# Kernel optimization log

Measured on AMD Instinct MI355X. Metric: run time of the kernel, lower is better.

## Reference

```python
import math
import jax, jax.numpy as jnp
from jax import lax

D_MODEL = 2048
BATCH = 4
SEQ = 2048
DEPTH = 4

GDN_HEADS = 8
GDN_HEAD_DIM = 128
GDN_WIDTH = GDN_HEADS * GDN_HEAD_DIM
GDN_CONV = 4
GDN_CHUNK = 64
RWKV_HEAD_DIM = 64
RWKV_HEADS = 16
RWKV_WIDTH = RWKV_HEADS * RWKV_HEAD_DIM
RWKV_DECAY_LORA = 96
RWKV_ICLR_LORA = 96
RWKV_SHIFT_COLS = 3 * RWKV_WIDTH + RWKV_DECAY_LORA + RWKV_ICLR_LORA
RWKV_LN_EPS = 64e-5
S5_GROUP = 16
S5_WIDTH = 1024
S5_GROUPS = S5_WIDTH // S5_GROUP
S5_STATE = 64
N_BRANCH = 3
BRANCH_WIDTH = 1024
NORM_EPS = 1e-6

SPLIT_SIZES = (3 * GDN_WIDTH, GDN_WIDTH, GDN_HEADS, GDN_HEADS,
               RWKV_SHIFT_COLS, RWKV_WIDTH,
               S5_WIDTH, S5_WIDTH,
               N_BRANCH * D_MODEL)
IN_COLS = sum(SPLIT_SIZES)


def _split_cols(t, sizes):
    out, start = [], 0
    for s in sizes:
        out.append(t[..., start:start + s])
        start += s
    return out


def rms_norm(x, w, eps=NORM_EPS):
    xf = x.astype(jnp.float32)
    y = xf * lax.rsqrt(jnp.mean(xf * xf, axis=-1, keepdims=True) + eps)
    return (y * w.astype(jnp.float32)).astype(x.dtype)


def l2_normalize(x, eps=1e-6):
    return x * lax.rsqrt(jnp.sum(x * x, axis=-1, keepdims=True) + eps)


def causal_depthwise_conv(x, w):
    k_width, ch = w.shape
    return lax.conv_general_dilated(x, w[:, None, :].astype(x.dtype), window_strides=(1,),
                                    padding=[(k_width - 1, 0)],
                                    dimension_numbers=('NWC', 'WIO', 'NWC'),
                                    feature_group_count=ch)


def _to_chunks(t, n):
    bsz, _, h = t.shape[:3]
    t = t.reshape((bsz, n, GDN_CHUNK, h) + t.shape[3:])
    return t.transpose((1, 0, 3, 2) + tuple(range(4, t.ndim)))


def gated_delta_rule_chunked(q, k, v, beta, g):
    bsz, seq, h, dk = q.shape
    dv = v.shape[-1]
    n = seq // GDN_CHUNK
    q, k, v, beta, g = (_to_chunks(t, n) for t in (q, k, v, beta, g))
    g_cum = jnp.cumsum(g, axis=-1)
    idx = jnp.arange(GDN_CHUNK)
    strict = idx[:, None] > idx[None, :]
    incl = idx[:, None] >= idx[None, :]
    diff = g_cum[..., :, None] - g_cum[..., None, :]
    decay_strict = jnp.exp(jnp.where(strict, diff, -jnp.inf))
    decay_incl = jnp.exp(jnp.where(incl, diff, -jnp.inf))
    k_beta = k * beta[..., None]
    lower = jnp.einsum('nbhcd,nbhsd->nbhcs', k_beta, k) * decay_strict
    eye = jnp.eye(GDN_CHUNK, dtype=q.dtype)
    t_mat = lax.linalg.triangular_solve(eye + lower, jnp.broadcast_to(eye, lower.shape),
                                        left_side=True, lower=True)
    u = jnp.einsum('nbhcs,nbhse->nbhce', t_mat, v * beta[..., None])
    w = jnp.einsum('nbhcs,nbhsd->nbhcd', t_mat, k_beta * jnp.exp(g_cum)[..., None])
    attn = jnp.einsum('nbhcd,nbhsd->nbhcs', q, k) * decay_incl
    q_dec = q * jnp.exp(g_cum)[..., None]
    g_last = g_cum[..., -1]
    k_dec = k * jnp.exp(g_last[..., None] - g_cum)[..., None]

    def step(state, xs):
        q_i, k_i, u_i, w_i, a_i, gl_i = xs
        v_new = u_i - jnp.einsum('bhcd,bhde->bhce', w_i, state)
        o_i = (jnp.einsum('bhcd,bhde->bhce', q_i, state)
               + jnp.einsum('bhcs,bhse->bhce', a_i, v_new))
        state = state * jnp.exp(gl_i)[..., None, None] + jnp.einsum('bhcd,bhce->bhde', k_i, v_new)
        return state, o_i

    s0 = jnp.zeros((bsz, h, dk, dv), jnp.float32)
    _, o = lax.scan(step, s0, (q_dec, k_dec, u, w, attn, g_last))
    return o.transpose(1, 0, 3, 2, 4).reshape(bsz, seq, h, dv)


def gdn_branch(qkv, z, b_logit, a_logit, conv_w, a_log, dt_bias, norm_w):
    bsz, seq, _ = qkv.shape
    qkv = jax.nn.silu(causal_depthwise_conv(qkv, conv_w)).astype(jnp.float32)
    q, k, v = jnp.split(qkv, 3, axis=-1)
    hs = (bsz, seq, GDN_HEADS, GDN_HEAD_DIM)
    q = l2_normalize(q.reshape(hs)) * (GDN_HEAD_DIM ** -0.5)
    k = l2_normalize(k.reshape(hs))
    v = v.reshape(hs)
    beta = jax.nn.sigmoid(b_logit.astype(jnp.float32))
    g = -jnp.exp(a_log.astype(jnp.float32)) * jax.nn.softplus(
        a_logit.astype(jnp.float32) + dt_bias.astype(jnp.float32))
    o = gated_delta_rule_chunked(q, k, v, beta, g)
    o = rms_norm(o, norm_w) * jax.nn.silu(z.astype(jnp.float32).reshape(hs))
    return o.reshape(bsz, seq, GDN_WIDTH)


def rwkv7_scan(r, w, k, v, kk, a):
    bsz, seq, h, n = r.shape

    def step(state, xs):
        r_t, w_t, k_t, v_t, kk_t, a_t = xs
        sa = jnp.einsum('bhvk,bhk->bhv', state, -kk_t)
        state = (state * w_t[:, :, None, :] + sa[..., None] * (kk_t * a_t)[:, :, None, :]
                 + v_t[..., None] * k_t[:, :, None, :])
        return state, jnp.einsum('bhvk,bhk->bhv', state, r_t)

    xs = tuple(t.transpose(1, 0, 2, 3) for t in (r, w, k, v, kk, a))
    s0 = jnp.zeros((bsz, h, n, n), jnp.float32)
    _, y = lax.scan(step, s0, xs)
    return y.transpose(1, 0, 2, 3)


def rwkv7_branch(feat, z, mu, w0, w_up, a0, a_up, k_k, k_a, r_k, lnx_w, lnx_b):
    bsz, seq, _ = feat.shape
    f32 = jnp.float32
    feat = feat.astype(f32)
    prev = jnp.pad(feat[:, :-1], ((0, 0), (1, 0), (0, 0)))
    feat = feat + (prev - feat) * mu.astype(f32)
    r, k, v, wl, al = _split_cols(feat, (RWKV_WIDTH,) * 3 + (RWKV_DECAY_LORA, RWKV_ICLR_LORA))
    w_pre = w0.astype(f32) + jnp.tanh(wl) @ w_up.astype(f32)
    decay = jnp.exp(-jnp.exp(-jax.nn.softplus(-w_pre) - 0.5))
    a = jax.nn.sigmoid(a0.astype(f32) + al @ a_up.astype(f32))
    hs = (bsz, seq, RWKV_HEADS, RWKV_HEAD_DIM)
    kk = l2_normalize((k * k_k.astype(f32)).reshape(hs))
    k = k * (1.0 + (a - 1.0) * k_a.astype(f32))
    r, k, v, a, decay = (t.reshape(hs) for t in (r, k, v, a, decay))
    y = rwkv7_scan(r, decay, k, v, kk, a)
    mean = jnp.mean(y, axis=-1, keepdims=True)
    var = jnp.mean(jnp.square(y - mean), axis=-1, keepdims=True)
    y = ((y - mean) * lax.rsqrt(var + RWKV_LN_EPS) * lnx_w.astype(f32).reshape(RWKV_HEADS, RWKV_HEAD_DIM)
         + lnx_b.astype(f32).reshape(RWKV_HEADS, RWKV_HEAD_DIM))
    y = y + jnp.sum(r * k * r_k.astype(f32), axis=-1, keepdims=True) * v
    y = y * jax.nn.silu(z.astype(f32).reshape(hs))
    return y.reshape(bsz, seq, RWKV_WIDTH)


def s5_branch(u, z, a_re, a_im, log_dt, b_re, b_im, c_re, c_im, d_skip, glu_w, glu_b):
    bsz, seq, _ = u.shape
    f32 = jnp.float32
    u = u.astype(f32)
    ug = u.reshape(bsz, seq, S5_GROUPS, S5_GROUP)
    a_re, a_im, b_re, b_im, c_re, c_im = (t.astype(f32) for t in (a_re, a_im, b_re, b_im, c_re, c_im))
    dt = jnp.exp(log_dt.astype(f32))[:, None]
    mag = jnp.exp(a_re * dt)
    ab_re, ab_im = mag * jnp.cos(a_im * dt), mag * jnp.sin(a_im * dt)
    den = a_re * a_re + a_im * a_im
    coef_re = ((ab_re - 1.0) * a_re + ab_im * a_im) / den
    coef_im = (ab_im * a_re - (ab_re - 1.0) * a_im) / den
    bb_re = coef_re[..., None] * b_re - coef_im[..., None] * b_im
    bb_im = coef_re[..., None] * b_im + coef_im[..., None] * b_re
    bu_re = jnp.einsum('gpc,blgc->blgp', bb_re, ug)
    bu_im = jnp.einsum('gpc,blgc->blgp', bb_im, ug)
    shp = (1, seq, S5_GROUPS, S5_STATE)
    a_re_t = jnp.broadcast_to(ab_re, shp)
    a_im_t = jnp.broadcast_to(ab_im, shp)

    def combine(e1, e2):
        a1r, a1i, b1r, b1i = e1
        a2r, a2i, b2r, b2i = e2
        return (a1r * a2r - a1i * a2i, a1r * a2i + a1i * a2r,
                a2r * b1r - a2i * b1i + b2r, a2r * b1i + a2i * b1r + b2i)

    _, _, s_re, s_im = lax.associative_scan(combine, (a_re_t, a_im_t, bu_re, bu_im), axis=1)
    y = jnp.einsum('gcp,blgp->blgc', c_re, s_re) - jnp.einsum('gcp,blgp->blgc', c_im, s_im)
    y = y.reshape(bsz, seq, S5_WIDTH) + d_skip.astype(f32) * u
    y = jax.nn.gelu(y)
    y = y * jax.nn.sigmoid(y @ glu_w.astype(f32) + glu_b.astype(f32))
    return y * jax.nn.silu(z.astype(f32))


def setup_inputs(seed: int = 0) -> dict:
    key = jax.random.key(seed)
    ks = iter(jax.random.split(key, 40))
    f32 = jnp.float32

    def nrm(shape, s):
        return s * jax.random.normal(next(ks), shape, f32)

    def unif(shape, lo, hi):
        return jax.random.uniform(next(ks), shape, f32, lo, hi)

    gdn_dt = jnp.exp(unif((DEPTH, GDN_HEADS), math.log(1e-3), math.log(1e-1)))
    return {
        "x": nrm((BATCH, SEQ, D_MODEL), 1.0),
        "norm_w": 1.0 + nrm((DEPTH, D_MODEL), 0.02),
        "w_in": nrm((DEPTH, D_MODEL, IN_COLS), D_MODEL ** -0.5),
        "gdn_conv_w": nrm((DEPTH, GDN_CONV, 3 * GDN_WIDTH), GDN_CONV ** -0.5),
        "gdn_a_log": jnp.log(unif((DEPTH, GDN_HEADS), 1.0, 16.0)),
        "gdn_dt_bias": jnp.log(jnp.expm1(gdn_dt)),
        "gdn_norm_w": 1.0 + nrm((DEPTH, GDN_HEAD_DIM), 0.02),
        "rwkv_mu": unif((DEPTH, RWKV_SHIFT_COLS), 0.0, 1.0),
        "rwkv_w0": unif((DEPTH, RWKV_WIDTH), -6.5, -1.5),
        "rwkv_w_up": nrm((DEPTH, RWKV_DECAY_LORA, RWKV_WIDTH), 0.5 * RWKV_DECAY_LORA ** -0.5),
        "rwkv_a0": nrm((DEPTH, RWKV_WIDTH), 0.1),
        "rwkv_a_up": nrm((DEPTH, RWKV_ICLR_LORA, RWKV_WIDTH), 0.5 * RWKV_ICLR_LORA ** -0.5),
        "rwkv_k_k": 0.85 + nrm((DEPTH, RWKV_WIDTH), 0.05),
        "rwkv_k_a": 1.0 + nrm((DEPTH, RWKV_WIDTH), 0.05),
        "rwkv_r_k": nrm((DEPTH, RWKV_HEADS, RWKV_HEAD_DIM), 0.1),
        "rwkv_lnx_w": 1.0 + nrm((DEPTH, RWKV_WIDTH), 0.02),
        "rwkv_lnx_b": nrm((DEPTH, RWKV_WIDTH), 0.02),
        "s5_a_re": -0.5 + nrm((DEPTH, S5_GROUPS, S5_STATE), 0.01),
        "s5_a_im": jnp.pi * jnp.arange(S5_STATE, dtype=f32)[None, None, :] + nrm((DEPTH, S5_GROUPS, S5_STATE), 0.01),
        "s5_log_dt": unif((DEPTH, S5_GROUPS), math.log(1e-3), math.log(1e-1)),
        "s5_b_re": nrm((DEPTH, S5_GROUPS, S5_STATE, S5_GROUP), (2 * S5_GROUP) ** -0.5),
        "s5_b_im": nrm((DEPTH, S5_GROUPS, S5_STATE, S5_GROUP), (2 * S5_GROUP) ** -0.5),
        "s5_c_re": nrm((DEPTH, S5_GROUPS, S5_GROUP, S5_STATE), (2 * S5_STATE) ** -0.5),
        "s5_c_im": nrm((DEPTH, S5_GROUPS, S5_GROUP, S5_STATE), (2 * S5_STATE) ** -0.5),
        "s5_d": nrm((DEPTH, S5_WIDTH), 1.0),
        "s5_glu_w": nrm((DEPTH, S5_WIDTH, S5_WIDTH), S5_WIDTH ** -0.5),
        "s5_glu_b": nrm((DEPTH, S5_WIDTH), 0.02),
# ... rest of the reference not shown
```

## Files before the change

kernel.hip:

```cpp
#include <hip/hip_runtime.h>
#include <hip/hip_cooperative_groups.h>
#include <cstdio>
#include <cstdint>
namespace cg = cooperative_groups;
namespace pg8 {
#define PG8_LAS __attribute__((address_space(3)))
typedef unsigned short bf16_t;
typedef short bf16x8 __attribute__((ext_vector_type(8)));
typedef float f32x4 __attribute__((ext_vector_type(4)));
typedef unsigned u32x4 __attribute__((ext_vector_type(4)));
constexpr int BM = 256, BK = 64, HALF = 128, HTB = HALF * BK * 2  , STAGE_BYTES = 8 * HTB, NXCD = 8, WGM = 8;

__host__ __device__ __forceinline__ int lds_byte(int r, int c) { const int st = (r >> 4) * 2 + (c >> 5), rr = r & 15, cc = c & 31, ob = rr * 64 + cc * 2; return st * 1024 + (ob ^ (((ob >> 9) & 1) << 5)); }
__host__ __device__ __forceinline__ void stage_rc(int b, int& R, int& C) { const int st = b / 1024, sb = b % 1024, swz = sb ^ (((sb >> 9) & 1) << 5); R = (st >> 1) * 16 + swz / 64; C = (st & 1) * 32 + (swz % 64) / 2; }
__host__ __device__ __forceinline__ int perm32(int rho) { const int n = rho >> 4, i = rho & 15; return 8 * (i >> 2) + 4 * n + (i & 3); }

struct Unit { int pm, pn; };
struct Gemm { const bf16_t* A; const bf16_t* Bt; int M, N, K, ld; };

struct StaticOrder {
    int nM, nN, nwg, G, c;
    __host__ __device__ void init(int M, int N, int G_, int c_) { nM = M / BM; nN = N / BM; nwg = nM * nN; G = G_; c = c_; }
    __host__ __device__ bool next(int i, Unit& u) const {
        const long L = (long)i * G + c; if (L >= nwg) return false;
// ... 131 lines not shown
            PG8_STAGE(PG8_SB(1, 1), b3 + hstep, voffB);
            PG8_WAIT_V(6); PG8_BAR; PG8_MMA(1, 1, At, B1); PG8_BAR;
            }
        }
        if constexpr (ALIGN_EPI) { if (wr == 0) PG8_BAR; }
        if constexpr (!Epi::AFTER_DRAIN) { E(acc, cur, wr, wc, fr, fq); S.done(cur); }
        if (!has_next) break;
#pragma unroll
        for (int a = 0; a < 2; ++a)
#pragma unroll
            for (int b = 0; b < 2; ++b)
#pragma unroll
                for (int m = 0; m < 4; ++m)
#pragma unroll
                    for (int n = 0; n < 2; ++n) acc[a][b][m][n] = (f32x4){0.f, 0.f, 0.f, 0.f};
        cur = nxt; cA = nA; cB = nB; ++ui;
        if constexpr (ALIGN_EPI) { if (wr == 1) PG8_BAR; }
    }
    PG8_WAIT_V(0);
    if constexpr (!ALIGN_EPI) { if (wr == 0) PG8_BAR; }
    PG8_BAR;
    if constexpr (Epi::AFTER_DRAIN) { E.fused(acc, cur, wr, wc, fr, fq, lds, wid, lane); S.done(cur); }
#undef PG8_SA
#undef PG8_SB
#undef PG8_STAGE
#undef PG8_LDA
#undef PG8_LDB
#undef PG8_MMA
#undef PG8_WAIT_V
#undef PG8_WAIT_L
#undef PG8_BAR
#undef PG8_SCHED
}
}

#define GAS __attribute__((address_space(1)))
#define LAS __attribute__((address_space(3)))
typedef unsigned short bf16;
typedef unsigned u32x4 __attribute__((ext_vector_type(4)));
typedef unsigned u32x2 __attribute__((ext_vector_type(2)));
typedef float f32x4 __attribute__((ext_vector_type(4)));
typedef float f32x2 __attribute__((ext_vector_type(2)));
typedef short bf16x8_t __attribute__((ext_vector_type(8)));

constexpr int NBATCH = 4, SEQ = 2048, TOK = NBATCH * SEQ, DM = 2048, DEPTH = 4;
constexpr int NIN = 16592, NINP = 16640;
constexpr int C_GQKV = 0, C_GZ = 3072, C_GB = 4096, C_GA = 4104, C_RF = 4112, C_RZ = 7376, C_SU = 8400, C_SZ = 9424, C_GATE = 10448;
constexpr int NWAVES = 8, NTHREADS = 512;
constexpr int LDS_BYTES = 147456;
constexpr int PH_PER_LAYER = 6, NPHASES = 2 + DEPTH * PH_PER_LAYER;

constexpr size_t MiB = 1u << 20;
constexpr size_t WS_WIN = 0, WS_WGLU = 260 * MiB, WS_WBR = 268 * MiB, WS_WOUT = 316 * MiB, WS_XN = 348 * MiB, WS_PROJ = 380 * MiB;
constexpr size_t WS_GQ = 640 * MiB, WS_GK = 672 * MiB, WS_GV = 704 * MiB, WS_GEG = 736 * MiB, WS_GBE = 737 * MiB, WS_GO = 738 * MiB;
constexpr size_t WS_RR = 770 * MiB, WS_RW = 802 * MiB, WS_RK = 834 * MiB, WS_RV = 866 * MiB, WS_RKK = 898 * MiB, WS_RKA = 930 * MiB, WS_RBON = 962 * MiB, WS_RY = 963 * MiB;
constexpr size_t WS_SY = 995 * MiB, WS_OBR = 1011 * MiB, WS_ACCF = 1059 * MiB, WS_MRG = 1123 * MiB, WS_CTL = 1155 * MiB, WS_LORA = 1156 * MiB, WS_END = 1158 * MiB;
constexpr size_t CTL_SS = 65536, CTL_ZERO_BYTES = CTL_SS + (size_t)DEPTH * TOK * 8;
constexpr int MISC_OFF = 147392;
static_assert((size_t)DEPTH * NINP * DM * 2 == 260 * MiB && (size_t)TOK * NINP * 2 == 260 * MiB, "ws map");

__device__ __forceinline__ unsigned f2bf(float f) { unsigned u = __builtin_bit_cast(unsigned, f); return (u + 0x7fffu + ((u >> 16) & 1u)) >> 16; }
__device__ __forceinline__ unsigned pk2(float lo, float hi) { unsigned r; asm("v_cvt_pk_bf16_f32 %0, %1, %2" : "=v"(r) : "v"(lo), "v"(hi)); return r; }
__device__ __forceinline__ float bflo(unsigned w) { return __builtin_bit_cast(float, w << 16); }
__device__ __forceinline__ float bfhi(unsigned w) { return __builtin_bit_cast(float, w & 0xffff0000u); }
__device__ __forceinline__ float bf1(bf16 h) { return __builtin_bit_cast(float, (unsigned)h << 16); }
__device__ __forceinline__ float sigmoidf_(float x) { return __builtin_amdgcn_rcpf(1.f + __expf(-x)); }
__device__ __forceinline__ float siluf_(float x) { return x * __builtin_amdgcn_rcpf(1.f + __expf(-x)); }
__device__ __forceinline__ float softplusf_(float x) { return x > 20.f ? x : log1pf(expf(x)); }
__device__ __forceinline__ float gelu_tanh(float y) { const float t = 0.7978845608028654f * (y + 0.044715f * y * y * y); const float th = 1.f - 2.f * __builtin_amdgcn_rcpf(1.f + __expf(2.f * t)); return 0.5f * y * (1.f + th); }
template <int CTRL> __device__ __forceinline__ float dppf(float v) { return __builtin_bit_cast(float, __builtin_amdgcn_update_dpp(0, __builtin_bit_cast(int, v), CTRL, 0xF, 0xF, true)); }
__device__ __forceinline__ float allred8(float v) { v += dppf<0xB1>(v); v += dppf<0x4E>(v); v += dppf<0x141>(v); return v; }
__device__ __forceinline__ float allred16(float v) { v = allred8(v); v += dppf<0x140>(v); return v; }
__device__ __forceinline__ float wave_sum(float v) {
#pragma unroll
    for (int o = 1; o < 64; o <<= 1) v += __shfl_xor(v, o);
    return v;
}
__device__ __forceinline__ void unpack8(const u32x4 w, float (&f)[8]) { f[0] = bflo(w.x); f[1] = bfhi(w.x); f[2] = bflo(w.y); f[3] = bfhi(w.y); f[4] = bflo(w.z); f[5] = bfhi(w.z); f[6] = bflo(w.w); f[7] = bfhi(w.w); }
__device__ __forceinline__ u32x4 pack8(const float (&f)[8]) { u32x4 w; w.x = pk2(f[0], f[1]); w.y = pk2(f[2], f[3]); w.z = pk2(f[4], f[5]); w.w = pk2(f[6], f[7]); return w; }

namespace pg8 {
struct EpiGlu {
    static constexpr bool PERM = true, AFTER_DRAIN = false;
    const bf16* Y1; const bf16* PROJ; const float* bias; bf16* O;
    __device__ __forceinline__ void operator()(const f32x4 (&acc)[2][2][4][2], const Unit& u, int wr, int wc, int fr, int fq) const {
        int row0 = u.pm * BM + wr * 64 + fr, col0 = u.pn * BM + wc * 32 + 8 * fq;
        asm volatile("" : "+v"(row0), "+v"(col0));
        f32x4 bb[2][2];
#pragma unroll
        for (int bj = 0; bj < 2; ++bj) { bb[bj][0] = *(const f32x4*)(bias + col0 + bj * HALF); bb[bj][1] = *(const f32x4*)(bias + col0 + bj * HALF + 4); }
        u32x4 yc = *(const u32x4*)(Y1 + (size_t)row0 * 1024 + col0), zc = *(const u32x4*)(PROJ + (size_t)row0 * NINP + C_SZ + col0);
#pragma unroll
        for (int it = 0; it < 16; ++it) {
            const int bj = it >> 3, ai = (it >> 2) & 1, m = it & 3;
            const size_t row = (size_t)(row0 + ai * HALF + m * 16); const int col = col0 + bj * HALF;
            u32x4 yn = yc, zn = zc;
            if (it + 1 < 16) { const int nb = (it + 1) >> 3, na = ((it + 1) >> 2) & 1, nm = (it + 1) & 3; const size_t nrow = (size_t)(row0 + na * HALF + nm * 16); const int ncol = col0 + nb * HALF;
                yn = *(const u32x4*)(Y1 + nrow * 1024 + ncol); zn = *(const u32x4*)(PROJ + nrow * NINP + C_SZ + ncol); }
            float y[8], z[8], o[8]; unpack8(yc, y); unpack8(zc, z);
            const f32x4 v0 = acc[ai][bj][m][0] + bb[bj][0], v1 = acc[ai][bj][m][1] + bb[bj][1];
            const float a[8] = {v0[0], v0[1], v0[2], v0[3], v1[0], v1[1], v1[2], v1[3]};
#pragma unroll
            for (int e = 0; e < 8; ++e) o[e] = y[e] * sigmoidf_(a[e]) * siluf_(z[e]);
            *(u32x4*)(O + row * 1024 + col) = pack8(o);
            yc = yn; zc = zn;
            asm volatile("" ::: "memory");
        }
// ... 174 lines not shown
    for (int i = 0; i < 16; ++i) v[i] = nv ? *(const f32x4*)(W + (size_t)(k0 + 4 * i + kr) * N + n0 + nq) : (f32x4){0.f, 0.f, 0.f, 0.f};
#pragma unroll
    for (int i = 0; i < 16; ++i) { LAS float* d = scr + (4 * i + kr) * 65 + nq; d[0] = v[i].x; d[1] = v[i].y; d[2] = v[i].z; d[3] = v[i].w; }
    asm volatile("s_waitcnt lgkmcnt(0)" ::: "memory");
    const int c = lane & 7;
#pragma unroll
    for (int j = 0; j < 8; ++j) { const int nn = (lane >> 3) + 8 * j; const LAS float* s = scr + (8 * c) * 65 + nn;
        u32x4 o; o.x = pk2(s[0 * 65], s[1 * 65]); o.y = pk2(s[2 * 65], s[3 * 65]); o.z = pk2(s[4 * 65], s[5 * 65]); o.w = pk2(s[6 * 65], s[7 * 65]);
        *(u32x4*)(WT + (size_t)(n0 + nn) * K + k0 + 8 * c) = o; }
    asm volatile("s_waitcnt lgkmcnt(0)" ::: "memory");
}

__device__ __forceinline__ void rms_row(const float* xrow, const float* w, bf16* obf, unsigned long long* ss, float* of32, int lane) {
    f32x4 v[8]; float s = 0.f;
#pragma unroll
    for (int j = 0; j < 8; ++j) { v[j] = *(const f32x4*)(xrow + 4 * lane + 256 * j); s += (v[j].x * v[j].x + v[j].y * v[j].y) + (v[j].z * v[j].z + v[j].w * v[j].w); }
    s = wave_sum(s);
    const float r = obf ? 1.f : 1.f / sqrtf(s * (1.f / DM) + 1e-6f);
#pragma unroll
    for (int j = 0; j < 8; ++j) { const f32x4 ww = *(const f32x4*)(w + 4 * lane + 256 * j); const f32x4 o = v[j] * r * ww;
        if (obf) { u32x2 p; p.x = pk2(o.x, o.y); p.y = pk2(o.z, o.w); *(u32x2*)(obf + 4 * lane + 256 * j) = p; }
        else *(f32x4*)(of32 + 4 * lane + 256 * j) = o; }
    if (obf && lane == 0) *ss = (unsigned long long)(s * 65536.f + 0.5f);
}

__device__ __forceinline__ void phase0(const Ctx& F, const Args& a) {
    LAS float* scr = (LAS float*)(F.lds + F.wave * 16640);
    constexpr int I_IN = 32 * 260, I_GLU = 16 * 16, I_BR = 16 * 32, I_OUT = 32 * 32, IL = I_IN + I_GLU + 3 * I_BR + I_OUT;
    bf16* WIN = (bf16*)(F.ws + WS_WIN); bf16* WGLU = (bf16*)(F.ws + WS_WGLU); bf16* WBR = (bf16*)(F.ws + WS_WBR); bf16* WOUT = (bf16*)(F.ws + WS_WOUT);
    for (int it = F.gw; it < DEPTH * IL; it += F.NGW) {
        const int l = it / IL; int r = it - l * IL;
        if (r < I_IN) { transpose_item(a.in[2] + (size_t)l * DM * NIN, DM, NIN, WIN + (size_t)l * NINP * DM, scr, r / 260, r % 260, F.lane); continue; } r -= I_IN;
        if (r < I_GLU) { transpose_item(a.in[25] + (size_t)l * 1024 * 1024, 1024, 1024, WGLU + (size_t)l * 1024 * 1024, scr, r / 16, r % 16, F.lane); continue; } r -= I_GLU;
        if (r < 3 * I_BR) { const int br = r / I_BR, r2 = r - br * I_BR;
            transpose_item(a.in[28] + (size_t)(l * 3 + br) * 1024 * DM, 1024, DM, WBR + (size_t)(l * 3 + br) * DM * 1024, scr, r2 / 32, r2 % 32, F.lane); continue; } r -= 3 * I_BR;
        transpose_item(a.in[29] + (size_t)l * DM * DM, DM, DM, WOUT + (size_t)l * DM * DM, scr, r / 32, r % 32, F.lane);
    }
    bf16* XN = (bf16*)(F.ws + WS_XN);
    {
        bf16* LT = (bf16*)(F.ws + WS_LORA);
        for (int it = F.gw * 64 + F.lane; it < DEPTH * 2 * 1024 * 12; it += F.NGW * 64) {
            const int kg = it % 12, n = (it / 12) & 1023, lw = it / (12 * 1024), l = lw >> 1, which = lw & 1;
            const float* src = (which ? a.in[11] : a.in[9]) + (size_t)l * 96 * 1024 + (size_t)(8 * kg) * 1024 + n;
            u32x4 o; o.x = pk2(src[0], src[1024]); o.y = pk2(src[2048], src[3072]); o.z = pk2(src[4096], src[5120]); o.w = pk2(src[6144], src[7168]);
            *(u32x4*)(LT + ((size_t)lw * 1024 + n) * 96 + 8 * kg) = o;
        }
    }
    unsigned long long* SS0 = (unsigned long long*)(F.ws + WS_CTL + CTL_SS);
    for (int m = F.gw; m < TOK; m += F.NGW) rms_row(a.in[0] + (size_t)m * DM, a.in[1], XN + (size_t)m * DM, SS0 + m, nullptr, F.lane);
}

__device__ __forceinline__ void prep_gdn(const Ctx& F, const Args& a, int l) {
    const bf16* PROJ = (const bf16*)(F.ws + WS_PROJ);
    float* GQ = (float*)(F.ws + WS_GQ); float* GK = (float*)(F.ws + WS_GK); float* GV = (float*)(F.ws + WS_GV); float* GEG = (float*)(F.ws + WS_GEG); float* GBE = (float*)(F.ws + WS_GBE);
    const float* cw = a.in[3] + (size_t)l * 4 * 3072;
    for (int it = F.gw; it < 2048; it += F.NGW) {
        const int h = it & 7, ch = (it >> 3) & 63, b = it >> 9;
        const int t0 = ch * 32; const int c = 2 * F.lane;
        float w[3][4][2], hist[3][3][2];
#pragma unroll
        for (int p = 0; p < 3; ++p)
#pragma unroll
            for (int j = 0; j < 4; ++j) { const f32x2 ww = *(const f32x2*)(cw + j * 3072 + p * 1024 + h * 128 + c); w[p][j][0] = ww.x; w[p][j][1] = ww.y; }
#pragma unroll
        for (int p = 0; p < 3; ++p)
#pragma unroll
            for (int j = 0; j < 3; ++j) { const int t = t0 - 3 + j; unsigned x = 0u;
                if (t >= 0) x = *(const unsigned*)(PROJ + (size_t)(b * SEQ + t) * NINP + C_GQKV + p * 1024 + h * 128 + c);
                hist[p][j][0] = bflo(x); hist[p][j][1] = bfhi(x); }
        const float alog = a.in[4][l * 8 + h], dtb = a.in[5][l * 8 + h]; const float aexp = expf(alog);
        unsigned raw[3][32];
#pragma unroll
        for (int tt = 0; tt < 32; ++tt)
#pragma unroll
            for (int p = 0; p < 3; ++p) raw[p][tt] = *(const unsigned*)(PROJ + (size_t)(b * SEQ + t0 + tt) * NINP + C_GQKV + p * 1024 + h * 128 + c);
#pragma unroll
        for (int tt = 0; tt < 32; ++tt) {
            const size_t tok = (size_t)(b * SEQ + t0 + tt);
            float o[3][2];
#pragma unroll
            for (int p = 0; p < 3; ++p) {
                const unsigned x = raw[p][tt];
                const float x0 = bflo(x), x1 = bfhi(x);
                const float y0 = w[p][0][0] * hist[p][0][0] + w[p][1][0] * hist[p][1][0] + w[p][2][0] * hist[p][2][0] + w[p][3][0] * x0;
                const float y1 = w[p][0][1] * hist[p][0][1] + w[p][1][1] * hist[p][1][1] + w[p][2][1] * hist[p][2][1] + w[p][3][1] * x1;
                hist[p][0][0] = hist[p][1][0]; hist[p][1][0] = hist[p][2][0]; hist[p][2][0] = x0;
                hist[p][0][1] = hist[p][1][1]; hist[p][1][1] = hist[p][2][1]; hist[p][2][1] = x1;
                o[p][0] = siluf_(y0); o[p][1] = siluf_(y1);
            }
            const float sq = wave_sum(o[0][0] * o[0][0] + o[0][1] * o[0][1]), sk = wave_sum(o[1][0] * o[1][0] + o[1][1] * o[1][1]);
            const float rq = 0.08838834764831845f * rsqrtf(sq + 1e-6f), rk = rsqrtf(sk + 1e-6f);
            const size_t off = tok * 1024 + h * 128 + c;
            *(unsigned*)((bf16*)GQ + off) = pk2(o[0][0] * rq, o[0][1] * rq);
            *(unsigned*)((bf16*)GK + off) = pk2(o[1][0] * rk, o[1][1] * rk);
            *(unsigned*)((bf16*)GV + off) = pk2(o[2][0], o[2][1]);
            if (F.lane == 0) {
                const float bl = bf1(PROJ[tok * NINP + C_GB + h]), al = bf1(PROJ[tok * NINP + C_GA + h]);
                GBE[tok * 8 + h] = sigmoidf_(bl);
                GEG[tok * 8 + h] = expf(-aexp * softplusf_(al + dtb));
            }
        }
    }
}

__device__ __forceinline__ float mix2(unsigned c, unsigned p, float mu0, float mu1, float& o1) {
    const float c0 = bflo(c), c1 = bfhi(c), p0 = bflo(p), p1 = bfhi(p);
    o1 = c1 + (p1 - c1) * mu1; return c0 + (p0 - c0) * mu0;
}
__device__ __forceinline__ void prep_rwkv(const Ctx& F, const Args& a, int l) {
    const bf16* PROJ = (const bf16*)(F.ws + WS_PROJ);
    float* RR = (float*)(F.ws + WS_RR); float* RW = (float*)(F.ws + WS_RW); float* RK = (float*)(F.ws + WS_RK); float* RV = (float*)(F.ws + WS_RV);
    float* RKK = (float*)(F.ws + WS_RKK); float* RKA = (float*)(F.ws + WS_RKA); float* RBON = (float*)(F.ws + WS_RBON);
    const float* mu = a.in[7] + (size_t)l * 3264; const float* w0 = a.in[8] + l * 1024; const float* wup = a.in[9] + (size_t)l * 96 * 1024;
    const float* a0 = a.in[10] + l * 1024; const float* aup = a.in[11] + (size_t)l * 96 * 1024; const float* kk_ = a.in[12] + l * 1024; const float* ka_ = a.in[13] + l * 1024; const float* rk_ = a.in[14] + l * 1024;
    constexpr int AROW = 104;
    LAS bf16* A1 = (LAS bf16*)F.lds; LAS bf16* A2 = A1 + 16 * AROW;
    LAS float* LW = (LAS float*)(F.lds + 8192); LAS float* LA = LW + 16 * 1024;
    const bf16* LTw = (const bf16*)(F.ws + WS_LORA) + (size_t)(2 * l) * 1024 * 96; const bf16* LTa = LTw + 1024 * 96;
    const int j = F.tid, c = 2 * j;
    const f32x2 mur = *(const f32x2*)(mu + c), muk = *(const f32x2*)(mu + 1024 + c), muv = *(const f32x2*)(mu + 2048 + c);
    const f32x2 w0v = *(const f32x2*)(w0 + c), a0v = *(const f32x2*)(a0 + c), kkv = *(const f32x2*)(kk_ + c), kav = *(const f32x2*)(ka_ + c), rkv = *(const f32x2*)(rk_ + c);
    for (int tile = F.vcu; tile < TOK / 16; tile += F.G) {
        __syncthreads();
        for (int e = F.tid; e < 16 * 192; e += NTHREADS) {
            const int tl = e / 192, i = e - tl * 192; const size_t tok = (size_t)tile * 16 + tl;
            const float cur = bf1(PROJ[tok * NINP + C_RF + 3072 + i]);
            const float prv = (tok & (SEQ - 1)) ? bf1(PROJ[(tok - 1) * NINP + C_RF + 3072 + i]) : 0.f;
            const float m = cur + (prv - cur) * mu[3072 + i];
            if (i < 96) A1[tl * AROW + i] = (bf16)f2bf(tanhf(m)); else A2[tl * AROW + i - 96] = (bf16)f2bf(m);
        }
        __syncthreads();
        {
            const int row = F.lane & 15, quad = F.lane >> 4;
            bf16x8_t fw[3], fa[3];
#pragma unroll
            for (int ks = 0; ks < 3; ++ks) { fw[ks] = *(const LAS bf16x8_t*)(A1 + row * AROW + 32 * ks + 8 * quad); fa[ks] = *(const LAS bf16x8_t*)(A2 + row * AROW + 32 * ks + 8 * quad); }
#pragma unroll 2
            for (int nt = 0; nt < 8; ++nt) {
                const int n = 128 * F.wave + 16 * nt + row;
                f32x4 aw = {0.f, 0.f, 0.f, 0.f}, aa = {0.f, 0.f, 0.f, 0.f};
#pragma unroll
                for (int ks = 0; ks < 3; ++ks) {
                    const bf16x8_t bw = *(const bf16x8_t*)(LTw + (size_t)n * 96 + 32 * ks + 8 * quad), ba = *(const bf16x8_t*)(LTa + (size_t)n * 96 + 32 * ks + 8 * quad);
                    aw = __builtin_amdgcn_mfma_f32_16x16x32_bf16(fw[ks], bw, aw, 0, 0, 0); aa = __builtin_amdgcn_mfma_f32_16x16x32_bf16(fa[ks], ba, aa, 0, 0, 0);
                    asm volatile("" :: "v"(bw), "v"(ba));
                }
#pragma unroll
                for (int r = 0; r < 4; ++r) { LW[(4 * quad + r) * 1024 + n] = aw[r]; LA[(4 * quad + r) * 1024 + n] = aa[r]; }
            }
        }
        __syncthreads();
        unsigned rw[17][3];
#pragma unroll
        for (int tl = 0; tl < 17; ++tl) { const size_t tok = (size_t)tile * 16 + tl - 1; const bool ok = tl > 0 || ((tok + 1) & (SEQ - 1)) != 0;
            const bf16* cp = PROJ + tok * NINP + C_RF + c;
#pragma unroll
            for (int q = 0; q < 3; ++q) rw[tl][q] = ok ? *(const unsigned*)(cp + 1024 * q) : 0u; }
#pragma unroll
        for (int tl = 0; tl < 16; ++tl) {
            const size_t tok = (size_t)tile * 16 + tl; const bool hp = (tok & (SEQ - 1)) != 0;
            const unsigned cr = rw[tl + 1][0], ck = rw[tl + 1][1], cv = rw[tl + 1][2];
            const unsigned pr = hp ? rw[tl][0] : 0u, pk = hp ? rw[tl][1] : 0u, pv = hp ? rw[tl][2] : 0u;
            float r1, k1, v1; const float r0 = mix2(cr, pr, mur.x, mur.y, r1), k0 = mix2(ck, pk, muk.x, muk.y, k1), v0 = mix2(cv, pv, muv.x, muv.y, v1);
            const f32x2 lw = *(const LAS f32x2*)(LW + tl * 1024 + c), la = *(const LAS f32x2*)(LA + tl * 1024 + c);
            const float wp0 = w0v.x + lw.x, wp1 = w0v.y + lw.y;
            const float d0 = __expf(-0.6065306597126334f * sigmoidf_(wp0)), d1 = __expf(-0.6065306597126334f * sigmoidf_(wp1));
            const float aa0 = sigmoidf_(a0v.x + la.x), aa1 = sigmoidf_(a0v.y + la.y);
            const float q0 = k0 * kkv.x, q1 = k1 * kkv.y;
            float ss = q0 * q0 + q1 * q1;
#pragma unroll
            for (int o = 1; o < 32; o <<= 1) ss += __shfl_xor(ss, o);
            const float rn = rsqrtf(ss + 1e-6f); const float n0 = q0 * rn, n1 = q1 * rn;
            const float km0 = k0 * (1.f + (aa0 - 1.f) * kav.x), km1 = k1 * (1.f + (aa1 - 1.f) * kav.y);
            float bo = r0 * km0 * rkv.x + r1 * km1 * rkv.y;
#pragma unroll
            for (int o = 1; o < 32; o <<= 1) bo += __shfl_xor(bo, o);
            const size_t off = tok * 1024 + c;
            *(unsigned*)((bf16*)RR + off) = pk2(r0, r1); *(f32x2*)(RW + off) = (f32x2){d0, d1}; *(unsigned*)((bf16*)RK + off) = pk2(km0, km1); *(unsigned*)((bf16*)RV + off) = pk2(v0, v1);
            *(f32x2*)(RKK + off) = (f32x2){-n0, -n1}; *(unsigned*)((bf16*)RKA + off) = pk2(n0 * aa0, n1 * aa1);
            if ((F.lane & 31) == 0) RBON[tok * 16 + (c >> 6)] = bo;
        }
    }
}

#ifndef SCM
#define SCM 7
#endif
#ifndef REPM
#define REPM 0
#endif
constexpr int CH = 32;
#define WFENCE() do { __builtin_amdgcn_fence(__ATOMIC_RELEASE, "wavefront"); asm volatile("s_waitcnt lgkmcnt(0)" ::: "memory"); __builtin_amdgcn_wave_barrier(); __builtin_amdgcn_fence(__ATOMIC_ACQUIRE, "wavefront"); } while (0)

struct GStep { f32x4 k0, k1, q0, q1; float v, eg, be; };
constexpr int G_BUF = 2 * CH * 128 + CH * 32 + 2 * CH;
__device__ __forceinline__ void gdn_lds(GStep& s, const LAS float* buf, int st, int rg, int colL) {
    s.k0 = *(const LAS f32x4*)(buf + st * 128 + rg * 4); s.k1 = *(const LAS f32x4*)(buf + st * 128 + 64 + rg * 4);
    s.q0 = *(const LAS f32x4*)(buf + CH * 128 + st * 128 + rg * 4); s.q1 = *(const LAS f32x4*)(buf + CH * 128 + st * 128 + 64 + rg * 4);
    s.v = buf[2 * CH * 128 + st * 32 + colL]; s.eg = buf[2 * CH * 128 + CH * 32 + st]; s.be = buf[2 * CH * 128 + CH * 32 + CH + st];
}
__device__ __forceinline__ void gdn_step(const GStep& s, f32x2 (&S)[4], LAS float* ob, bool wr) {
    const f32x2 k01 = s.k0.xy, k23 = s.k0.zw, k45 = s.k1.xy, k67 = s.k1.zw;
    const f32x2 a2 = (k01 * S[0] + k23 * S[1]) + (k45 * S[2] + k67 * S[3]);
    const float ks = allred16(a2.x + a2.y);
    const float cc = s.be * (s.v - s.eg * ks);
    S[0] = S[0] * s.eg + k01 * cc; S[1] = S[1] * s.eg + k23 * cc; S[2] = S[2] * s.eg + k45 * cc; S[3] = S[3] * s.eg + k67 * cc;
    const f32x2 o2 = (s.q0.xy * S[0] + s.q0.zw * S[1]) + (s.q1.xy * S[2] + s.q1.zw * S[3]);
    const float o = allred16(o2.x + o2.y);
    if (wr) *ob = o;
}
struct GStage { u32x4 k, q, v; float e; };
__device__ __forceinline__ void gdn_gload(GStage& g, const bf16* GK, const bf16* GQ, const bf16* GV, const float* GEG, const float* GBE, int t0, int tid) {
    { const int st = tid >> 4, f8 = tid & 15; g.k = *(const u32x4*)(GK + (size_t)(t0 + st) * 1024 + 8 * f8); g.q = *(const u32x4*)(GQ + (size_t)(t0 + st) * 1024 + 8 * f8); }
    { const int i = tid & 127; g.v = *(const u32x4*)(GV + (size_t)(t0 + (i >> 2)) * 1024 + 8 * (i & 3)); }
    { const int i = tid & 63; const float* p = (i < 32 ? GEG : GBE); g.e = p[(size_t)(t0 + (i & 31)) * 8]; }
}
__device__ __forceinline__ void st8(LAS float* d, const u32x4 w) { float f[8]; unpack8(w, f); *(LAS f32x4*)d = (f32x4){f[0], f[1], f[2], f[3]}; *(LAS f32x4*)(d + 4) = (f32x4){f[4], f[5], f[6], f[7]}; }
__device__ __forceinline__ void gdn_gstore(const GStage& g, LAS float* buf, int tid) {
    st8(buf + 8 * tid, g.k); st8(buf + CH * 128 + 8 * tid, g.q);
    if (tid < 128) st8(buf + 2 * CH * 128 + 8 * tid, g.v);
    else if (tid >= 256 && tid < 320) buf[2 * CH * 128 + CH * 32 + (tid - 256)] = g.e;
}
__device__ __forceinline__ void gdn_block(const Ctx& F, int vb) {
    const int bh = vb >> 2, qt = vb & 3, b = bh >> 3, h = bh & 7, colL = F.wave * 4 + (F.lane >> 4), rg = F.lane & 15;
    const size_t base = (size_t)b * SEQ;
    const bf16* GK = (const bf16*)(F.ws + WS_GK) + base * 1024 + h * 128; const bf16* GQ = (const bf16*)(F.ws + WS_GQ) + base * 1024 + h * 128;
    const bf16* GV = (const bf16*)(F.ws + WS_GV) + base * 1024 + h * 128 + qt * 32;
    const float* GEG = (const float*)(F.ws + WS_GEG) + base * 8 + h; const float* GBE = (const float*)(F.ws + WS_GBE) + base * 8 + h;
    float* GO = (float*)(F.ws + WS_GO) + base * 1024 + h * 128 + qt * 32;
    LAS float* lb = (LAS float*)F.lds; LAS float* obase = lb + 2 * G_BUF;
    f32x2 S[4] = {{0.f, 0.f}, {0.f, 0.f}, {0.f, 0.f}, {0.f, 0.f}};
    const bool wr = rg == 0;
    GStage g;
    gdn_gload(g, GK, GQ, GV, GEG, GBE, 0, F.tid); gdn_gstore(g, lb, F.tid);
    __syncthreads();
    for (int c = 0; c < SEQ / CH; ++c) {
        const LAS float* buf = lb + (c & 1) * G_BUF; LAS float* ob = obase + (c & 1) * (CH * 32) + colL;
        if (c + 1 < SEQ / CH) gdn_gload(g, GK, GQ, GV, GEG, GBE, (c + 1) * CH, F.tid);
        GStep R0, R1, R2, R3;
        gdn_lds(R0, buf, 0, rg, colL); gdn_lds(R1, buf, 1, rg, colL);
#pragma unroll 1
        for (int s = 0; s < CH; s += 4) {
            gdn_lds(R2, buf, s + 2, rg, colL); gdn_step(R0, S, ob + s * 32, wr);
            gdn_lds(R3, buf, s + 3, rg, colL); gdn_step(R1, S, ob + (s + 1) * 32, wr);
            gdn_lds(R0, buf, (s + 4) & (CH - 1), rg, colL); gdn_step(R2, S, ob + (s + 2) * 32, wr);
            gdn_lds(R1, buf, (s + 5) & (CH - 1), rg, colL); gdn_step(R3, S, ob + (s + 3) * 32, wr);
        }
        if (c + 1 < SEQ / CH) gdn_gstore(g, lb + ((c + 1) & 1) * G_BUF, F.tid);
        __syncthreads();
        if (F.tid < 256) *(f32x4*)(GO + (size_t)(c * CH + (F.tid >> 3)) * 1024 + 4 * (F.tid & 7)) = *(const LAS f32x4*)(obase + (c & 1) * (CH * 32) + 4 * F.tid);
    }
}

struct RStep { f32x4 w, n, a, k, r; float v; };
constexpr int R_BUF = CH * (5 * 64 + 32);
__device__ __forceinline__ void rwkv_lds(RStep& s, const LAS float* buf, int st, int cq, int rowL) {
    s.w = *(const LAS f32x4*)(buf + st * 64 + 4 * cq); s.n = *(const LAS f32x4*)(buf + CH * 64 + st * 64 + 4 * cq); s.a = *(const LAS f32x4*)(buf + 2 * CH * 64 + st * 64 + 4 * cq);
    s.k = *(const LAS f32x4*)(buf + 3 * CH * 64 + st * 64 + 4 * cq); s.r = *(const LAS f32x4*)(buf + 4 * CH * 64 + st * 64 + 4 * cq); s.v = buf[5 * CH * 64 + st * 32 + rowL];
}
__device__ __forceinline__ void rwkv_step(const RStep& s, f32x4& S, LAS float* ob, bool wr) {
    float sa = (S.x * s.n.x + S.y * s.n.y) + (S.z * s.n.z + S.w * s.n.w);
    sa = allred16(sa);
    S = S * s.w + sa * s.a + s.v * s.k;
    float y = (S.x * s.r.x + S.y * s.r.y) + (S.z * s.r.z + S.w * s.r.w);
    y = allred16(y);
    if (wr) *ob = y;
}
struct RStage { f32x4 x[2]; u32x4 y[3], v; };
__device__ __forceinline__ void rwkv_gload(RStage& g, const float* RW, const float* RN, const bf16* RA, const bf16* RKp, const bf16* RRp, const bf16* RV, int t0, int tid) {
    { const int st = tid >> 4, f4 = tid & 15; g.x[0] = *(const f32x4*)(RW + (size_t)(t0 + st) * 1024 + 4 * f4); g.x[1] = *(const f32x4*)(RN + (size_t)(t0 + st) * 1024 + 4 * f4); }
    { const int i = tid & 255; const size_t o = (size_t)(t0 + (i >> 3)) * 1024 + 8 * (i & 7); g.y[0] = *(const u32x4*)(RA + o); g.y[1] = *(const u32x4*)(RKp + o); g.y[2] = *(const u32x4*)(RRp + o); }
    { const int i = tid & 127; g.v = *(const u32x4*)(RV + (size_t)(t0 + (i >> 2)) * 1024 + 8 * (i & 3)); }
}
__device__ __forceinline__ void rwkv_gstore(const RStage& g, LAS float* buf, int tid) {
    *(LAS f32x4*)(buf + 4 * tid) = g.x[0]; *(LAS f32x4*)(buf + CH * 64 + 4 * tid) = g.x[1];
    if (tid < 256) { st8(buf + 2 * CH * 64 + 8 * tid, g.y[0]); st8(buf + 3 * CH * 64 + 8 * tid, g.y[1]); st8(buf + 4 * CH * 64 + 8 * tid, g.y[2]); }
    else if (tid < 384) st8(buf + 5 * CH * 64 + 8 * (tid - 256), g.v);
}
__device__ __forceinline__ void rwkv_block(const Ctx& F, int vb) {
    const int bh = vb >> 1, hf = vb & 1, b = bh >> 4, h = bh & 15, rowL = F.wave * 4 + (F.lane >> 4), cq = F.lane & 15;
    const size_t base = (size_t)b * SEQ * 1024 + h * 64;
    const float* RW = (const float*)(F.ws + WS_RW) + base; const float* RN = (const float*)(F.ws + WS_RKK) + base;
    const bf16* RA = (const bf16*)(F.ws + WS_RKA) + base; const bf16* RKp = (const bf16*)(F.ws + WS_RK) + base; const bf16* RRp = (const bf16*)(F.ws + WS_RR) + base;
    const bf16* RV = (const bf16*)(F.ws + WS_RV) + base + hf * 32;
    float* RY = (float*)(F.ws + WS_RY) + base + hf * 32;
    LAS float* lb = (LAS float*)F.lds; LAS float* obase = lb + 2 * R_BUF;
    f32x4 S = {0.f, 0.f, 0.f, 0.f};
    const bool wr = cq == 0;
    RStage g;
    rwkv_gload(g, RW, RN, RA, RKp, RRp, RV, 0, F.tid); rwkv_gstore(g, lb, F.tid);
    __syncthreads();
    for (int c = 0; c < SEQ / CH; ++c) {
        const LAS float* buf = lb + (c & 1) * R_BUF; LAS float* ob = obase + (c & 1) * (CH * 32) + rowL;
        if (c + 1 < SEQ / CH) rwkv_gload(g, RW, RN, RA, RKp, RRp, RV, (c + 1) * CH, F.tid);
        RStep R0, R1, R2, R3;
        rwkv_lds(R0, buf, 0, cq, rowL); rwkv_lds(R1, buf, 1, cq, rowL);
#pragma unroll 1
        for (int s = 0; s < CH; s += 4) {
            rwkv_lds(R2, buf, s + 2, cq, rowL); rwkv_step(R0, S, ob + s * 32, wr);
// ... 257 lines not shown
```

Measured before the change: 5.883 ms.

## Process gated DeltaNet recurrence two tokens per step using precomputed key/query dot products

The GDN recurrence now advances two timesteps per iteration. The pairwise dot products k1·k2, q1·k1, q2·k1 and q2·k2 are precomputed in prep_gdn and stored in a new workspace slot, so the four state-vector reductions for a token pair run together in one DPP chain. This halves the serialized cross-lane reduction latency per token, at the cost of extra prep work, an extra global buffer and more registers. Gate and beta values are rearranged in LDS so a pair's values load as one vector.

```diff
diff --git a/kernel.hip b/kernel.hip
--- a/kernel.hip
+++ b/kernel.hip
@@ -207,7 +207,7 @@
 
 constexpr size_t MiB = 1u << 20;
 constexpr size_t WS_WIN = 0, WS_WGLU = 260 * MiB, WS_WBR = 268 * MiB, WS_WOUT = 316 * MiB, WS_XN = 348 * MiB, WS_PROJ = 380 * MiB;
-constexpr size_t WS_GQ = 640 * MiB, WS_GK = 672 * MiB, WS_GV = 704 * MiB, WS_GEG = 736 * MiB, WS_GBE = 737 * MiB, WS_GO = 738 * MiB;
+constexpr size_t WS_GQ = 640 * MiB, WS_GK = 672 * MiB, WS_GV = 704 * MiB, WS_GEG = 736 * MiB, WS_GBE = 737 * MiB, WS_GSC = 737 * MiB + 512 * 1024, WS_GO = 738 * MiB;
 constexpr size_t WS_RR = 770 * MiB, WS_RW = 802 * MiB, WS_RK = 834 * MiB, WS_RV = 866 * MiB, WS_RKK = 898 * MiB, WS_RKA = 930 * MiB, WS_RBON = 962 * MiB, WS_RY = 963 * MiB;
 constexpr size_t WS_SY = 995 * MiB, WS_OBR = 1011 * MiB, WS_ACCF = 1059 * MiB, WS_MRG = 1123 * MiB, WS_CTL = 1155 * MiB, WS_LORA = 1156 * MiB, WS_END = 1158 * MiB;
 constexpr size_t CTL_SS = 65536, CTL_ZERO_BYTES = CTL_SS + (size_t)DEPTH * TOK * 8;
@@ -488,7 +488,7 @@
 
 __device__ __forceinline__ void prep_gdn(const Ctx& F, const Args& a, int l) {
     const bf16* PROJ = (const bf16*)(F.ws + WS_PROJ);
-    float* GQ = (float*)(F.ws + WS_GQ); float* GK = (float*)(F.ws + WS_GK); float* GV = (float*)(F.ws + WS_GV); float* GEG = (float*)(F.ws + WS_GEG); float* GBE = (float*)(F.ws + WS_GBE);
+    float* GQ = (float*)(F.ws + WS_GQ); float* GK = (float*)(F.ws + WS_GK); float* GV = (float*)(F.ws + WS_GV); float* GEG = (float*)(F.ws + WS_GEG); float* GBE = (float*)(F.ws + WS_GBE); f32x4* GSC = (f32x4*)(F.ws + WS_GSC);
     const float* cw = a.in[3] + (size_t)l * 4 * 3072;
     for (int it = F.gw; it < 2048; it += F.NGW) {
         const int h = it & 7, ch = (it >> 3) & 63, b = it >> 9;
@@ -505,6 +505,7 @@
                 if (t >= 0) x = *(const unsigned*)(PROJ + (size_t)(b * SEQ + t) * NINP + C_GQKV + p * 1024 + h * 128 + c);
                 hist[p][j][0] = bflo(x); hist[p][j][1] = bfhi(x); }
         const float alog = a.in[4][l * 8 + h], dtb = a.in[5][l * 8 + h]; const float aexp = expf(alog);
+        float kp0 = 0.f, kp1 = 0.f, qkprev = 0.f;
         unsigned raw[3][32];
 #pragma unroll
         for (int tt = 0; tt < 32; ++tt)
@@ -527,9 +528,17 @@
             const float sq = wave_sum(o[0][0] * o[0][0] + o[0][1] * o[0][1]), sk = wave_sum(o[1][0] * o[1][0] + o[1][1] * o[1][1]);
             const float rq = 0.08838834764831845f * rsqrtf(sq + 1e-6f), rk = rsqrtf(sk + 1e-6f);
             const size_t off = tok * 1024 + h * 128 + c;
-            *(unsigned*)((bf16*)GQ + off) = pk2(o[0][0] * rq, o[0][1] * rq);
-            *(unsigned*)((bf16*)GK + off) = pk2(o[1][0] * rk, o[1][1] * rk);
+            const unsigned qp = pk2(o[0][0] * rq, o[0][1] * rq), kp = pk2(o[1][0] * rk, o[1][1] * rk);
+            *(unsigned*)((bf16*)GQ + off) = qp;
+            *(unsigned*)((bf16*)GK + off) = kp;
             *(unsigned*)((bf16*)GV + off) = pk2(o[2][0], o[2][1]);
+            {
+                const float qn0 = bflo(qp), qn1 = bfhi(qp), kn0 = bflo(kp), kn1 = bfhi(kp);
+                const float qk = wave_sum(qn0 * kn0 + qn1 * kn1);
+                if (tt & 1) { const float kk = wave_sum(kp0 * kn0 + kp1 * kn1), qkp = wave_sum(qn0 * kp0 + qn1 * kp1);
+                    if (F.lane == 0) GSC[(tok >> 1) * 8 + h] = (f32x4){kk, qkprev, qkp, qk}; }
+                else { kp0 = kn0; kp1 = kn1; qkprev = qk; }
+            }
             if (F.lane == 0) {
                 const float bl = bf1(PROJ[tok * NINP + C_GB + h]), al = bf1(PROJ[tok * NINP + C_GA + h]);
                 GBE[tok * 8 + h] = sigmoidf_(bl);
@@ -628,34 +637,44 @@
 constexpr int CH = 32;
 #define WFENCE() do { __builtin_amdgcn_fence(__ATOMIC_RELEASE, "wavefront"); asm volatile("s_waitcnt lgkmcnt(0)" ::: "memory"); __builtin_amdgcn_wave_barrier(); __builtin_amdgcn_fence(__ATOMIC_ACQUIRE, "wavefront"); } while (0)
 
-struct GStep { f32x4 k0, k1, q0, q1; float v, eg, be; };
-constexpr int G_BUF = 2 * CH * 128 + CH * 32 + 2 * CH;
-__device__ __forceinline__ void gdn_lds(GStep& s, const LAS float* buf, int st, int rg, int colL) {
-    s.k0 = *(const LAS f32x4*)(buf + st * 128 + rg * 4); s.k1 = *(const LAS f32x4*)(buf + st * 128 + 64 + rg * 4);
-    s.q0 = *(const LAS f32x4*)(buf + CH * 128 + st * 128 + rg * 4); s.q1 = *(const LAS f32x4*)(buf + CH * 128 + st * 128 + 64 + rg * 4);
-    s.v = buf[2 * CH * 128 + st * 32 + colL]; s.eg = buf[2 * CH * 128 + CH * 32 + st]; s.be = buf[2 * CH * 128 + CH * 32 + CH + st];
-}
-__device__ __forceinline__ void gdn_step(const GStep& s, f32x2 (&S)[4], LAS float* ob, bool wr) {
-    const f32x2 k01 = s.k0.xy, k23 = s.k0.zw, k45 = s.k1.xy, k67 = s.k1.zw;
-    const f32x2 a2 = (k01 * S[0] + k23 * S[1]) + (k45 * S[2] + k67 * S[3]);
-    const float ks = allred16(a2.x + a2.y);
-    const float cc = s.be * (s.v - s.eg * ks);
-    S[0] = S[0] * s.eg + k01 * cc; S[1] = S[1] * s.eg + k23 * cc; S[2] = S[2] * s.eg + k45 * cc; S[3] = S[3] * s.eg + k67 * cc;
-    const f32x2 o2 = (s.q0.xy * S[0] + s.q0.zw * S[1]) + (s.q1.xy * S[2] + s.q1.zw * S[3]);
-    const float o = allred16(o2.x + o2.y);
-    if (wr) *ob = o;
-}
-struct GStage { u32x4 k, q, v; float e; };
-__device__ __forceinline__ void gdn_gload(GStage& g, const bf16* GK, const bf16* GQ, const bf16* GV, const float* GEG, const float* GBE, int t0, int tid) {
+struct GPair { f32x4 k1a, k1b, k2a, k2b, q1a, q1b, q2a, q2b, eb, sc; float v1, v2; };
+constexpr int G_BUF = 2 * CH * 128 + CH * 32 + 4 * CH;
+__device__ __forceinline__ void gdn_lds(GPair& s, const LAS float* buf, int pr, int rg, int colL) {
+    const LAS float* kp = buf + 2 * pr * 128 + rg * 4; const LAS float* qp = kp + CH * 128;
+    s.k1a = *(const LAS f32x4*)kp; s.k1b = *(const LAS f32x4*)(kp + 64); s.k2a = *(const LAS f32x4*)(kp + 128); s.k2b = *(const LAS f32x4*)(kp + 192);
+    s.q1a = *(const LAS f32x4*)qp; s.q1b = *(const LAS f32x4*)(qp + 64); s.q2a = *(const LAS f32x4*)(qp + 128); s.q2b = *(const LAS f32x4*)(qp + 192);
+    s.v1 = buf[2 * CH * 128 + 2 * pr * 32 + colL]; s.v2 = buf[2 * CH * 128 + (2 * pr + 1) * 32 + colL];
+    s.eb = *(const LAS f32x4*)(buf + 2 * CH * 128 + CH * 32 + 4 * pr); s.sc = *(const LAS f32x4*)(buf + 2 * CH * 128 + CH * 32 + 2 * CH + 4 * pr);
+}
+__device__ __forceinline__ float dot8(const f32x4 a, const f32x4 b, const f32x2 (&S)[4]) { const f32x2 t = (a.xy * S[0] + a.zw * S[1]) + (b.xy * S[2] + b.zw * S[3]); return t.x + t.y; }
+#define DPP4(CTRL) do { d1 += dppf<CTRL>(d1); d2 += dppf<CTRL>(d2); e1 += dppf<CTRL>(e1); e2 += dppf<CTRL>(e2); } while (0)
+__device__ __forceinline__ void gdn_pair(const GPair& s, f32x2 (&S)[4], LAS float* ob, bool wr) {
+    float d1 = dot8(s.k1a, s.k1b, S), d2 = dot8(s.k2a, s.k2b, S), e1 = dot8(s.q1a, s.q1b, S), e2 = dot8(s.q2a, s.q2b, S);
+    DPP4(0xB1); DPP4(0x4E); DPP4(0x141); DPP4(0x140);
+    const float g1 = s.eb.x, b1 = s.eb.y, g2 = s.eb.z, b2 = s.eb.w;
+    const float c1 = b1 * (s.v1 - g1 * d1);
+    const float c2 = b2 * (s.v2 - g2 * (g1 * d2 + c1 * s.sc.x));
+    const float o1 = g1 * e1 + c1 * s.sc.y;
+    const float o2 = g2 * (g1 * e2 + c1 * s.sc.z) + c2 * s.sc.w;
+    const float gg = g1 * g2, f1 = g2 * c1;
+    S[0] = S[0] * gg + s.k1a.xy * f1 + s.k2a.xy * c2; S[1] = S[1] * gg + s.k1a.zw * f1 + s.k2a.zw * c2;
+    S[2] = S[2] * gg + s.k1b.xy * f1 + s.k2b.xy * c2; S[3] = S[3] * gg + s.k1b.zw * f1 + s.k2b.zw * c2;
+    if (wr) { ob[0] = o1; ob[32] = o2; }
+}
+#undef DPP4
+struct GStage { u32x4 k, q, v; f32x4 sc; float e; };
+__device__ __forceinline__ void gdn_gload(GStage& g, const bf16* GK, const bf16* GQ, const bf16* GV, const float* GEG, const float* GBE, const f32x4* GSC, int t0, int tid) {
     { const int st = tid >> 4, f8 = tid & 15; g.k = *(const u32x4*)(GK + (size_t)(t0 + st) * 1024 + 8 * f8); g.q = *(const u32x4*)(GQ + (size_t)(t0 + st) * 1024 + 8 * f8); }
     { const int i = tid & 127; g.v = *(const u32x4*)(GV + (size_t)(t0 + (i >> 2)) * 1024 + 8 * (i & 3)); }
     { const int i = tid & 63; const float* p = (i < 32 ? GEG : GBE); g.e = p[(size_t)(t0 + (i & 31)) * 8]; }
+    g.sc = GSC[(size_t)((t0 >> 1) + (tid & 15)) * 8];
 }
 __device__ __forceinline__ void st8(LAS float* d, const u32x4 w) { float f[8]; unpack8(w, f); *(LAS f32x4*)d = (f32x4){f[0], f[1], f[2], f[3]}; *(LAS f32x4*)(d + 4) = (f32x4){f[4], f[5], f[6], f[7]}; }
 __device__ __forceinline__ void gdn_gstore(const GStage& g, LAS float* buf, int tid) {
     st8(buf + 8 * tid, g.k); st8(buf + CH * 128 + 8 * tid, g.q);
     if (tid < 128) st8(buf + 2 * CH * 128 + 8 * tid, g.v);
-    else if (tid >= 256 && tid < 320) buf[2 * CH * 128 + CH * 32 + (tid - 256)] = g.e;
+    else if (tid >= 256 && tid < 320) { const int i = tid - 256, st = i & 31, wh = i >> 5; buf[2 * CH * 128 + CH * 32 + (st >> 1) * 4 + (st & 1) * 2 + wh] = g.e; }
+    else if (tid >= 320 && tid < 336) *(LAS f32x4*)(buf + 2 * CH * 128 + CH * 32 + 2 * CH + 4 * (tid - 320)) = g.sc;
 }
 __device__ __forceinline__ void gdn_block(const Ctx& F, int vb) {
     const int bh = vb >> 2, qt = vb & 3, b = bh >> 3, h = bh & 7, colL = F.wave * 4 + (F.lane >> 4), rg = F.lane & 15;
@@ -663,24 +682,23 @@
     const bf16* GK = (const bf16*)(F.ws + WS_GK) + base * 1024 + h * 128; const bf16* GQ = (const bf16*)(F.ws + WS_GQ) + base * 1024 + h * 128;
     const bf16* GV = (const bf16*)(F.ws + WS_GV) + base * 1024 + h * 128 + qt * 32;
     const float* GEG = (const float*)(F.ws + WS_GEG) + base * 8 + h; const float* GBE = (const float*)(F.ws + WS_GBE) + base * 8 + h;
+    const f32x4* GSC = (const f32x4*)(F.ws + WS_GSC) + (base >> 1) * 8 + h;
     float* GO = (float*)(F.ws + WS_GO) + base * 1024 + h * 128 + qt * 32;
     LAS float* lb = (LAS float*)F.lds; LAS float* obase = lb + 2 * G_BUF;
     f32x2 S[4] = {{0.f, 0.f}, {0.f, 0.f}, {0.f, 0.f}, {0.f, 0.f}};
     const bool wr = rg == 0;
     GStage g;
-    gdn_gload(g, GK, GQ, GV, GEG, GBE, 0, F.tid); gdn_gstore(g, lb, F.tid);
+    gdn_gload(g, GK, GQ, GV, GEG, GBE, GSC, 0, F.tid); gdn_gstore(g, lb, F.tid);
     __syncthreads();
     for (int c = 0; c < SEQ / CH; ++c) {
         const LAS float* buf = lb + (c & 1) * G_BUF; LAS float* ob = obase + (c & 1) * (CH * 32) + colL;
-        if (c + 1 < SEQ / CH) gdn_gload(g, GK, GQ, GV, GEG, GBE, (c + 1) * CH, F.tid);
-        GStep R0, R1, R2, R3;
-        gdn_lds(R0, buf, 0, rg, colL); gdn_lds(R1, buf, 1, rg, colL);
+        if (c + 1 < SEQ / CH) gdn_gload(g, GK, GQ, GV, GEG, GBE, GSC, (c + 1) * CH, F.tid);
+        GPair P0, P1;
+        gdn_lds(P0, buf, 0, rg, colL);
 #pragma unroll 1
-        for (int s = 0; s < CH; s += 4) {
-            gdn_lds(R2, buf, s + 2, rg, colL); gdn_step(R0, S, ob + s * 32, wr);
-            gdn_lds(R3, buf, s + 3, rg, colL); gdn_step(R1, S, ob + (s + 1) * 32, wr);
-            gdn_lds(R0, buf, (s + 4) & (CH - 1), rg, colL); gdn_step(R2, S, ob + (s + 2) * 32, wr);
-            gdn_lds(R1, buf, (s + 5) & (CH - 1), rg, colL); gdn_step(R3, S, ob + (s + 3) * 32, wr);
+        for (int pr = 0; pr < CH / 2; pr += 2) {
+            gdn_lds(P1, buf, pr + 1, rg, colL); gdn_pair(P0, S, ob + 2 * pr * 32, wr);
+            gdn_lds(P0, buf, (pr + 2) & (CH / 2 - 1), rg, colL); gdn_pair(P1, S, ob + (2 * pr + 2) * 32, wr);
         }
         if (c + 1 < SEQ / CH) gdn_gstore(g, lb + ((c + 1) & 1) * G_BUF, F.tid);
         __syncthreads();
```

After: 5.774 ms, median of 3. No clear change (-1.9%).
